# Optimization experiments

Hardware: AMD Instinct MI355X
Metric: run time of the kernel (lower is better)

The kernel has to match this reference:

```python
import jax, jax.numpy as jnp
from jax import lax

D_MODEL = 1024
BATCH = 4
SEQ = 4096
DEPTH = 2

GRID_W = 64
CTX_LEN = 256
EPS = 1e-6
ROPE_BASE = 10000.0

CONV_CH = 256
CONV_K = 31
RET_HEADS = 4
RET_DK = 64
RET_DV = 64
RET_CHUNK = 64
MLA_HEADS = 8
MLA_Q_RANK = 256
MLA_KV_RANK = 128
MLA_NOPE = 64
MLA_ROPE = 32
MLA_V = 64
D_MIX = CONV_CH + RET_HEADS * RET_DV + MLA_HEADS * MLA_V
PROJ_SIZES = (2 * CONV_CH, RET_HEADS * RET_DK, RET_HEADS * RET_DK, RET_HEADS * RET_DV, RET_HEADS * RET_DV,
              MLA_Q_RANK, MLA_KV_RANK, MLA_ROPE)
D_IN = 2 * CONV_CH + 2 * RET_HEADS * RET_DK + 2 * RET_HEADS * RET_DV + MLA_Q_RANK + MLA_KV_RANK + MLA_ROPE
D_FF = ((8 * D_MODEL // 3 + 255) // 256) * 256
ATTN_BLOCK = 128


def rmsnorm(x, g):
    xf = x.astype(jnp.float32)
    y = xf * lax.rsqrt(jnp.mean(xf * xf, axis=-1, keepdims=True) + EPS)
    return (y * g.astype(jnp.float32)).astype(x.dtype)


def layernorm(x, g, b):
    xf = x.astype(jnp.float32)
    mu = jnp.mean(xf, axis=-1, keepdims=True)
    var = jnp.mean(jnp.square(xf - mu), axis=-1, keepdims=True)
    y = (xf - mu) * lax.rsqrt(var + EPS)
    return (y * g.astype(jnp.float32) + b.astype(jnp.float32)).astype(x.dtype)


def modulate(h, shift, scale):
    return h * (1.0 + scale[:, None, :]) + shift[:, None, :]


def _rotate_half_axis(x, pos):
    f = x.shape[-1] // 2
    inv = ROPE_BASE ** (-jnp.arange(f, dtype=jnp.float32) / f)
    ang = pos.astype(jnp.float32)[:, None] * inv[None, :]
    cos = jnp.cos(ang)[None, :, None, :]
    sin = jnp.sin(ang)[None, :, None, :]
    xf = x.astype(jnp.float32)
    x1, x2 = xf[..., :f], xf[..., f:]
    return jnp.concatenate([x1 * cos - x2 * sin, x1 * sin + x2 * cos], axis=-1).astype(x.dtype)


def rope_2d(x, row, col):
    h = x.shape[-1] // 2
    return jnp.concatenate([_rotate_half_axis(x[..., :h], row), _rotate_half_axis(x[..., h:], col)], axis=-1)


def split_proj(p):
    B, T, _ = p.shape
    parts = []
    off = 0
    for s in PROJ_SIZES:
        parts.append(p[..., off:off + s])
        off += s
    a, q, k, v, g, cq, ckv, kr = parts
    q = q.reshape(B, T, RET_HEADS, RET_DK)
    k = k.reshape(B, T, RET_HEADS, RET_DK) * (RET_DK ** -0.5)
    v = v.reshape(B, T, RET_HEADS, RET_DV)
    return a, q, k, v, g, cq, ckv, kr


def conv_module(a, w_dw, b_dw, ln_g, ln_b):
    u, gt = jnp.split(a, 2, axis=-1)
    y = u * jax.nn.sigmoid(gt)
    y = lax.conv_general_dilated(y, w_dw[:, None, :], window_strides=(1,),
                                 padding=[(CONV_K // 2, CONV_K // 2)],
                                 dimension_numbers=('NWC', 'WIO', 'NWC'),
                                 feature_group_count=CONV_CH) + b_dw
    return jax.nn.silu(layernorm(y, ln_g, ln_b))


def retention_dir(q, k, v, log_g, s0, strict):
    B, T, H, DK = q.shape
    DV = v.shape[-1]
    C = RET_CHUNK
    N = T // C

    def chunks(t):
        return t.astype(jnp.float32).reshape(B, N, C, H, t.shape[-1]).transpose(1, 0, 3, 2, 4)

    qc, kc, vc = chunks(q), chunks(k), chunks(v)
    lg = log_g.astype(jnp.float32)[:, None]
    idx = jnp.arange(C, dtype=jnp.float32)
    diff = idx[:, None] - idx[None, :]
    mask = (diff > 0) if strict else (diff >= 0)
    dmat = jnp.where(mask[None], jnp.exp(lg[:, :, None] * jnp.maximum(diff, 0.0)[None]), 0.0)
    xi = jnp.exp(lg * (idx + 1.0))[:, :, None]
    zeta = jnp.exp(lg * (C - 1.0 - idx))[:, :, None]
    g_chunk = jnp.exp(lg * C)[:, :, None]

    def step(s, inp):
        qi, ki, vi = inp
        inner = jnp.einsum('bhcd,bhmd->bhcm', qi, ki) * dmat
        o = jnp.einsum('bhcm,bhmv->bhcv', inner, vi) + jnp.einsum('bhcd,bhdv->bhcv', qi, s) * xi
        s = s * g_chunk + jnp.einsum('bhmd,bhmv->bhdv', ki * zeta, vi)
        return s, o

    s, o = lax.scan(step, s0, (qc, kc, vc))
    o = o.transpose(1, 0, 3, 2, 4).reshape(B, T, H, DV)
    return o, s


def retention_bidir(q, k, v, log_g, s_fwd, s_bwd):
    o_f, sf = retention_dir(q, k, v, log_g[0], s_fwd, False)
    o_b, sb = retention_dir(q[:, ::-1], k[:, ::-1], v[:, ::-1], log_g[1], s_bwd, True)
    return o_f + o_b[:, ::-1], sf, sb


def retention_final_states(k, v, log_g):
    T = k.shape[1]
    pos = jnp.arange(T, dtype=jnp.float32)
    lg = log_g.astype(jnp.float32)
    wf = jnp.exp(lg[0][None, :] * (T - 1.0 - pos)[:, None])
    wb = jnp.exp(lg[1][None, :] * pos[:, None])
    kf = k.astype(jnp.float32)
    vf = v.astype(jnp.float32)
    sf = jnp.einsum('bthd,th,bthv->bhdv', kf, wf, vf)
    sb = jnp.einsum('bthd,th,bthv->bhdv', kf, wb, vf)
    return sf, sb


def head_groupnorm(o, g):
    B, T, H, DV = o.shape
    mu = jnp.mean(o, axis=-1, keepdims=True)
    var = jnp.mean(jnp.square(o - mu), axis=-1, keepdims=True)
    y = ((o - mu) * lax.rsqrt(var + EPS)).reshape(B, T, H * DV)
    return y * g.astype(jnp.float32)


def mla_q(cq, q_norm_g, w_uq, row, col):
    B, T, _ = cq.shape
    q = (rmsnorm(cq, q_norm_g) @ w_uq).reshape(B, T, MLA_HEADS, MLA_NOPE + MLA_ROPE)
    q_nope, q_rope = q[..., :MLA_NOPE], q[..., MLA_NOPE:]
    if row is not None:
        q_rope = rope_2d(q_rope, row, col)
    return jnp.concatenate([q_nope, q_rope], axis=-1)


def mla_kv(ckv, kr, kv_norm_g, w_ukv, row, col):
    B, T, _ = ckv.shape
    kv = (rmsnorm(ckv, kv_norm_g) @ w_ukv).reshape(B, T, MLA_HEADS, MLA_NOPE + MLA_V)
    k_nope, v = kv[..., :MLA_NOPE], kv[..., MLA_NOPE:]
    kr = kr[:, :, None, :]
    if row is not None:
        kr = rope_2d(kr, row, col)
    k = jnp.concatenate([k_nope, jnp.broadcast_to(kr, (B, T, MLA_HEADS, MLA_ROPE))], axis=-1)
    return k, v


def block_attention(q, k, v):
    B, T, H, dq = q.shape
    dv = v.shape[-1]
    nb = T // ATTN_BLOCK
    scale = dq ** -0.5
    qb = q.reshape(B, nb, ATTN_BLOCK, H, dq).transpose(1, 0, 2, 3, 4)

    def one(qi):
        s = jnp.einsum('bqhd,bkhd->bhqk', qi, k).astype(jnp.float32) * scale
        p = jax.nn.softmax(s, axis=-1).astype(v.dtype)
        return jnp.einsum('bhqk,bkhd->bqhd', p, v)

    o = lax.map(one, qb)
    return o.transpose(1, 0, 2, 3, 4).reshape(B, T, H * dv)


def mixer_out(a, o_ret, g, att, conv_w, conv_b, conv_ln_g, conv_ln_b, ret_gn_g, w_out):
    y_conv = conv_module(a, conv_w, conv_b, conv_ln_g, conv_ln_b)
    y_ret = head_groupnorm(o_ret, ret_gn_g).astype(g.dtype) * jax.nn.silu(g)
    return jnp.concatenate([y_conv, y_ret, att], axis=-1) @ w_out


def swiglu(h, w1, w2):
    u, gt = jnp.split(h @ w1, 2, axis=-1)
    return (jax.nn.silu(gt) * u) @ w2


def setup_inputs(seed: int = 0) -> dict:
    key = jax.random.key(seed)
    ks = iter(jax.random.split(key, 32))
    L = DEPTH

    def nrm(shape, scale):
        return jax.random.normal(next(ks), shape, jnp.float32) * scale

    def gain(n):
        return 1.0 + nrm((L, n), 0.02)

    base = jnp.log1p(-jnp.power(2.0, -5.0 - jnp.arange(RET_HEADS, dtype=jnp.float32)))
    return {
        "x": nrm((BATCH, SEQ, D_MODEL), 1.0),
        "c": nrm((BATCH, D_MODEL), 1.0),
        "ctx": nrm((BATCH, CTX_LEN, D_MODEL), 1.0),
        "c_ctx": nrm((D_MODEL,), 1.0),
        "mod_w": nrm((L, D_MODEL, 6 * D_MODEL), 0.5 * D_MODEL ** -0.5),
        "mod_b": nrm((L, 6 * D_MODEL), 0.02),
        "pre1_g": gain(D_MODEL),
        "post1_g": gain(D_MODEL),
        "pre2_g": gain(D_MODEL),
        "post2_g": gain(D_MODEL),
        "w_in": nrm((L, D_MODEL, D_IN), D_MODEL ** -0.5),
        "conv_w": nrm((L, CONV_K, CONV_CH), CONV_K ** -0.5),
        "conv_b": nrm((L, CONV_CH), 0.02),
        "conv_ln_g": gain(CONV_CH),
        "conv_ln_b": nrm((L, CONV_CH), 0.02),
        "ret_log_decay": base[None, None, :] * jnp.exp(nrm((L, 2, RET_HEADS), 0.1)),
        "ret_gn_g": gain(RET_HEADS * RET_DV),
        "mla_q_norm_g": gain(MLA_Q_RANK),
        "mla_w_uq": nrm((L, MLA_Q_RANK, MLA_HEADS * (MLA_NOPE + MLA_ROPE)), MLA_Q_RANK ** -0.5),
        "mla_kv_norm_g": gain(MLA_KV_RANK),
        "mla_w_ukv": nrm((L, MLA_KV_RANK, MLA_HEADS * (MLA_NOPE + MLA_V)), MLA_KV_RANK ** -0.5),
        "w_out": nrm((L, D_MIX, D_MODEL), D_MIX ** -0.5),
        "ffn_w_in": nrm((L, D_MODEL, 2 * D_FF), D_MODEL ** -0.5),
        "ffn_w_out": nrm((L, D_FF, D_MODEL), D_FF ** -0.5),
    }


def reference(x, c, ctx, c_ctx, mod_w, mod_b, pre1_g, post1_g, pre2_g, post2_g, w_in, conv_w, conv_b,
              conv_ln_g, conv_ln_b, ret_log_decay, ret_gn_g, mla_q_norm_g, mla_w_uq, mla_kv_norm_g, mla_w_ukv,
              w_out, ffn_w_in, ffn_w_out):
    B, T, _ = x.shape
    ROWS = T // GRID_W
    row = jnp.repeat(jnp.arange(ROWS, dtype=jnp.int32), GRID_W)
    col = jnp.tile(jnp.arange(GRID_W, dtype=jnp.int32), ROWS)
    xc = ctx
    for l in range(DEPTH):
        last = l == DEPTH - 1
        sh1, sc1, g1, sh2, sc2, g2 = jnp.split(jax.nn.silu(c) @ mod_w[l] + mod_b[l], 6, axis=-1)
        csh1, csc1, cg1, csh2, csc2, cg2 = jnp.split(jax.nn.silu(c_ctx)[None] @ mod_w[l] + mod_b[l], 6, axis=-1)

        pl = modulate(rmsnorm(x, pre1_g[l]), sh1, sc1) @ w_in[l]
        pc = modulate(rmsnorm(xc, pre1_g[l]), csh1, csc1) @ w_in[l]
        aL, qL, kL, vL, gL, cqL, ckvL, krL = split_proj(pl)
        aC, qC, kC, vC, gC, cqC, ckvC, krC = split_proj(pc)

        lgd = ret_log_decay[l]
        if last:
            sf, sb = retention_final_states(kC, vC, lgd)
        else:
            zeros = jnp.zeros((B, RET_HEADS, RET_DK, RET_DV), jnp.float32)
            oC_ret, sf, sb = retention_bidir(qC, kC, vC, lgd, zeros, zeros)
        oL_ret, _, _ = retention_bidir(rope_2d(qL, row, col), rope_2d(kL, row, col), vL, lgd, sf, sb)

        kmC, vmC = mla_kv(ckvC, krC, mla_kv_norm_g[l], mla_w_ukv[l], None, None)
        kmL, vmL = mla_kv(ckvL, krL, mla_kv_norm_g[l], mla_w_ukv[l], row, col)
        qmL = mla_q(cqL, mla_q_norm_g[l], mla_w_uq[l], row, col)
        attL = block_attention(qmL, jnp.concatenate([kmC, kmL], axis=1), jnp.concatenate([vmC, vmL], axis=1))

        yL = mixer_out(aL, oL_ret, gL, attL, conv_w[l], conv_b[l], conv_ln_g[l], conv_ln_b[l], ret_gn_g[l], w_out[l])
        x = x + g1[:, None, :] * rmsnorm(yL, post1_g[l])
        if not last:
            qmC = mla_q(cqC, mla_q_norm_g[l], mla_w_uq[l], None, None)
            attC = block_attention(qmC, kmC, vmC)
            yC = mixer_out(aC, oC_ret, gC, attC, conv_w[l], conv_b[l], conv_ln_g[l], conv_ln_b[l], ret_gn_g[l], w_out[l])
            xc = xc + cg1[:, None, :] * rmsnorm(yC, post1_g[l])

        hL = swiglu(modulate(rmsnorm(x, pre2_g[l]), sh2, sc2), ffn_w_in[l], ffn_w_out[l])
        x = x + g2[:, None, :] * rmsnorm(hL, post2_g[l])
        if not last:
            hC = swiglu(modulate(rmsnorm(xc, pre2_g[l]), csh2, csc2), ffn_w_in[l], ffn_w_out[l])
            xc = xc + cg2[:, None, :] * rmsnorm(hC, post2_g[l])
    return x
```

## Files before the change

### kernel.hip

```cpp
#include <hip/hip_runtime.h>
#include <hip/hip_cooperative_groups.h>
#include <stdint.h>
#include <cstdio>
namespace cg = cooperative_groups;

typedef unsigned short bf16_t;
typedef __attribute__((ext_vector_type(8))) short bf16x8;
typedef __attribute__((ext_vector_type(16))) float f32x16;
typedef __attribute__((ext_vector_type(4))) unsigned u32x4;

#define DEV __device__ __forceinline__
#define MFMA(a, b, c) __builtin_amdgcn_mfma_f32_32x32x16_bf16((a), (b), (c), 0, 0, 0)

constexpr int DM = 1024;
constexpr int NB = 4;
constexpr int SEQ = 4096;
constexpr int CTXL = 256;
constexpr int NL = NB * SEQ;
constexpr int NC = NB * CTXL;
constexpr int MR = NL + NC;
constexpr int DIN = 1952;
constexpr int PST = 2048;
constexpr int DFF = 2816;
constexpr int SKV = CTXL + SEQ;
constexpr float EPSF = 1e-6f;

constexpr size_t WT_WIN = 0;
constexpr size_t WT_WOUT = WT_WIN + (size_t)2048 * 1024 * 2;
constexpr size_t WT_FIN = WT_WOUT + (size_t)1024 * 1024 * 2;
constexpr size_t WT_FOUT = WT_FIN + (size_t)5632 * 1024 * 2;
constexpr size_t WT_UQ = WT_FOUT + (size_t)1024 * 2816 * 2;
constexpr size_t WT_UKV = WT_UQ + (size_t)1024 * 256 * 2;
constexpr size_t OFF_MODV = WT_UKV + (size_t)1024 * 128 * 2;
constexpr size_t OFF_TAB16 = OFF_MODV + (size_t)2 * 5 * 6144 * 4;
constexpr size_t OFF_TAB8 = OFF_TAB16 + (size_t)64 * 16 * 8;
constexpr size_t OFF_XC = OFF_TAB8 + (size_t)64 * 8 * 8;
constexpr size_t OFF_R1 = OFF_XC + (size_t)NC * DM * 4;
constexpr size_t OFF_P = OFF_R1;
constexpr size_t OFF_KTF = OFF_P + (size_t)MR * PST * 2;
constexpr size_t OFF_KTB = OFF_KTF + (size_t)256 * MR * 2;
constexpr size_t OFF_VRT = OFF_KTB + (size_t)256 * MR * 2;
constexpr size_t OFF_ACT = OFF_R1;
constexpr size_t R1_SIZE = (size_t)MR * DFF * 2;
constexpr size_t OFF_R2 = OFF_R1 + R1_SIZE;
constexpr size_t OFF_ST = OFF_R2;
constexpr size_t OFF_QM = OFF_ST + (size_t)2 * 4 * 4 * 68 * 4096 * 2;
constexpr size_t OFF_QC = OFF_QM + (size_t)NB * 8 * SEQ * 96 * 2;
constexpr size_t OFF_KM = OFF_QC + (size_t)NB * 8 * CTXL * 96 * 2;
constexpr size_t OFF_VT = OFF_KM + (size_t)NB * 8 * SKV * 96 * 2;
constexpr size_t R2_SIZE = (OFF_VT + (size_t)NB * 8 * 64 * SKV * 2) - OFF_R2;
constexpr size_t OFF_Y = OFF_R2;
constexpr size_t OFF_ABUF = OFF_R2 + (size_t)MR * DM * 2;
constexpr size_t OFF_UBUF = OFF_ABUF;
static_assert((size_t)2 * 4 * 4 * 68 * 4096 * 4 <= (size_t)MR * DM * 2, "UBUF");
constexpr size_t OFF_CAT = OFF_R2 + R2_SIZE;
constexpr size_t WS_TOTAL = OFF_CAT + (size_t)MR * DM * 2;
static_assert(OFF_VRT + (size_t)256 * MR * 2 <= OFF_R1 + R1_SIZE, "R1 overflow");
static_assert(OFF_ABUF + (size_t)MR * DM * 2 <= OFF_R2 + R2_SIZE, "R2 overflow");
constexpr size_t OFF_BAR = WS_TOTAL;
static_assert(OFF_BAR + 16384 <= (size_t)256 * 1024 * 1024, "ws overflow");

struct Params {
  const float *x, *c, *ctx, *c_ctx, *mod_w, *mod_b, *pre1_g, *post1_g, *pre2_g, *post2_g, *w_in, *conv_w, *conv_b,
      *conv_ln_g, *conv_ln_b, *ret_log_decay, *ret_gn_g, *mla_q_norm_g, *mla_w_uq, *mla_kv_norm_g, *mla_w_ukv, *w_out,
      *ffn_w_in, *ffn_w_out;
  float* out;
  unsigned char* ws;
  int ph_lo, ph_hi;
};

typedef __bf16 bf16v2_t __attribute__((ext_vector_type(2)));
typedef float f32v2_t __attribute__((ext_vector_type(2)));
DEV unsigned cvtpk(float lo, float hi) {
  f32v2_t v = {lo, hi};
  bf16v2_t b = __builtin_convertvector(v, bf16v2_t);
  return __builtin_bit_cast(unsigned, b);
}
DEV int otid() {
  int t;
  asm volatile("v_mov_b32 %0, %1" : "=v"(t) : "v"((int)threadIdx.x));
  return t;
}
DEV float bf2f(bf16_t u) { return __uint_as_float(((unsigned)u) << 16); }
DEV float bflo(unsigned u) { return __uint_as_float(u << 16); }
DEV float bfhi(unsigned u) { return __uint_as_float(u & 0xffff0000u); }
DEV float siluf(float x) { return x / (1.f + __expf(-x)); }
DEV float wave_sum(float v) {
  v += __shfl_xor(v, 32);
  v += __shfl_xor(v, 16);
  v += __shfl_xor(v, 8);
  v += __shfl_xor(v, 4);
  v += __shfl_xor(v, 2);
  v += __shfl_xor(v, 1);
  return v;
}
DEV int nloc(int reg, int hh) { return (reg & 3) + 8 * (reg >> 2) + 4 * hh; }
DEV void zero16(f32x16& a) {
#pragma unroll
  for (int i = 0; i < 16; i++) a[i] = 0.f;
}

DEV void gemm_main(const bf16_t* __restrict__ A, int lda, const bf16_t* __restrict__ Bt, int ldb, int nk, int m0,
                   int n0, unsigned char* smem, f32x16 (&acc)[2][2]) {
  const int tid = otid(), lane = tid & 63, w = tid >> 6;
  const int wm = w & 1, wn = w >> 1, r = lane & 31, hh = lane >> 5;
  const int lc = tid & 7, lr = tid >> 3;
  const bf16_t* ga = A + (size_t)(m0 + lr) * lda + lc * 8;
  const bf16_t* gb = Bt + (size_t)(n0 + lr) * ldb + lc * 8;
  const size_t sa32 = (size_t)32 * lda, sb32 = (size_t)32 * ldb;
  uint4 xa0, xa1, xa2, xa3, xb0, xb1, xb2, xb3;
  uint4 ya0, ya1, ya2, ya3, yb0, yb1, yb2, yb3;
#define GLOAD(P, ko)                                  \
  P##a0 = *(const uint4*)(ga + (ko));                 \
  P##a1 = *(const uint4*)(ga + sa32 + (ko));          \
  P##a2 = *(const uint4*)(ga + 2 * sa32 + (ko));      \
  P##a3 = *(const uint4*)(ga + 3 * sa32 + (ko));      \
  P##b0 = *(const uint4*)(gb + (ko));                 \
  P##b1 = *(const uint4*)(gb + sb32 + (ko));          \
  P##b2 = *(const uint4*)(gb + 2 * sb32 + (ko));      \
  P##b3 = *(const uint4*)(gb + 3 * sb32 + (ko));
#define LWRITE(P, buf)                                              \
  *(uint4*)(smem + (buf) * 16384 + wofs) = P##a0;                   \
  *(uint4*)(smem + (buf) * 16384 + wofs + 4096) = P##a1;            \
  *(uint4*)(smem + (buf) * 16384 + wofs + 8192) = P##a2;            \
  *(uint4*)(smem + (buf) * 16384 + wofs + 12288) = P##a3;           \
  *(uint4*)(smem + 32768 + (buf) * 16384 + wofs) = P##b0;           \
  *(uint4*)(smem + 32768 + (buf) * 16384 + wofs + 4096) = P##b1;    \
  *(uint4*)(smem + 32768 + (buf) * 16384 + wofs + 8192) = P##b2;    \
  *(uint4*)(smem + 32768 + (buf) * 16384 + wofs + 12288) = P##b3;
#define FRAG(s, A0, A1, B0, B1)                                   \
  {                                                               \
    const int ch = ((2 * (s) + hh) ^ rsw) << 4;                   \
    A0 = *(const bf16x8*)(cB + aoff + ch);                        \
    A1 = *(const bf16x8*)(cB + aoff + 4096 + ch);                 \
    B0 = *(const bf16x8*)(cA + boff + ch);                        \
    B1 = *(const bf16x8*)(cA + boff + 4096 + ch);                 \
  }
#define MM(A0, A1, B0, B1)                \
  acc[0][0] = MFMA(A0, B0, acc[0][0]);    \
  acc[0][1] = MFMA(A0, B1, acc[0][1]);    \
  acc[1][0] = MFMA(A1, B0, acc[1][0]);    \
  acc[1][1] = MFMA(A1, B1, acc[1][1]);
#define COMPUTE(buf)                                              \
// ... 131 lines not shown
        *(uint2*)(dst + 16 * q) = v;
      }
    }
}
DEV void stage_transposed(f32x16 (&acc)[2][2], float sc0, float sc1, unsigned char* smem) {
  const int lane = otid() & 63, w = otid() >> 6;
  const int wm = w & 1, wn = w >> 1, r = lane & 31, hh = lane >> 5;
#pragma unroll
  for (int ni = 0; ni < 2; ni++)
#pragma unroll
    for (int mi = 0; mi < 2; mi++) {
      const float sc = mi ? sc1 : sc0;
      unsigned char* dst = smem + (wn * 64 + ni * 32 + 4 * hh) * 272 + (wm * 64 + mi * 32 + r) * 2;
#pragma unroll
      for (int rg = 0; rg < 16; rg += 2) {
        const unsigned u = cvtpk(acc[ni][mi][rg] * sc, acc[ni][mi][rg + 1] * sc);
        const int o0 = ((rg & 3) + 8 * (rg >> 2)) * 272;
        *(bf16_t*)(dst + o0) = (bf16_t)(u & 0xffff);
        *(bf16_t*)(dst + o0 + 272) = (bf16_t)(u >> 16);
      }
    }
}
DEV void flush_tile(bf16_t* dst, size_t ld, unsigned char* smem) {
  const int tid = otid();
#pragma unroll
  for (int i = 0; i < 8; i++) {
    const int idx = tid + 256 * i;
    const int row = idx >> 4, ch = idx & 15;
    const uint4 v = *(const uint4*)(smem + row * 272 + ch * 16);
    *(uint4*)(dst + (size_t)row * ld + ch * 8) = v;
  }
}

DEV void epi_win(const Params& p, int l, f32x16 (&acc)[2][2], int m0, int n0, unsigned char* smem) {
  const int lane = otid() & 63, w = otid() >> 6;
  const int wm = w & 1, wn = w >> 1, r = lane & 31, hh = lane >> 5;
  bf16_t* P = (bf16_t*)(p.ws + OFF_P);
  const float2* tab16 = (const float2*)(p.ws + OFF_TAB16);
  const float2* tab8 = (const float2*)(p.ws + OFF_TAB8);
  const bool isq = n0 >= 512 && n0 < 768, isk = n0 >= 768 && n0 < 1024, isv = n0 >= 1024 && n0 < 1280;
  if (isq || isk || n0 == 1920) {
#pragma unroll
    for (int ni = 0; ni < 2; ni++)
#pragma unroll
      for (int mi = 0; mi < 2; mi++) {
        const int nt0 = n0 + wn * 64 + ni * 32;
        const int m = m0 + wm * 64 + mi * 32 + r;
        const bool lat = m < NL;
        const int t = m & 4095;
        if (n0 == 1920) {
          if (nt0 == 1920 && lat) {
#pragma unroll
            for (int g = 0; g < 2; g++) {
              const int pos = g ? (t & 63) : (t >> 6);
#pragma unroll
              for (int e = 0; e < 4; e++) {
                const int rg = 8 * g + e;
                const float2 cs = tab8[pos * 8 + e + 4 * hh];
                const float x1 = acc[ni][mi][rg], x2 = acc[ni][mi][rg + 4];
                acc[ni][mi][rg] = x1 * cs.x - x2 * cs.y;
                acc[ni][mi][rg + 4] = x1 * cs.y + x2 * cs.x;
              }
            }
          }
        } else {
          if (lat) {
            const int pos = ((nt0 >> 5) & 1) ? (t & 63) : (t >> 6);
#pragma unroll
            for (int rg = 0; rg < 8; rg++) {
              const int i = (rg & 3) + 8 * (rg >> 2) + 4 * hh;
              const float2 cs = tab16[pos * 16 + i];
              const float x1 = acc[ni][mi][rg], x2 = acc[ni][mi][rg + 8];
              acc[ni][mi][rg] = x1 * cs.x - x2 * cs.y;
              acc[ni][mi][rg + 8] = x1 * cs.y + x2 * cs.x;
            }
          }
          if (isk) {
#pragma unroll
            for (int i = 0; i < 16; i++) acc[ni][mi][i] *= 0.125f;
          }
        }
      }
  }
  if (!isv) {
    stage_rowmajor(acc, smem);
    __syncthreads();
    flush_tile(P + (size_t)m0 * PST + n0, PST, smem);
    __syncthreads();
  }
  if (isk) {
    const float* lgd = p.ret_log_decay + l * 8;
    const int hk = ((n0 - 768) >> 6) + wn;
    const float lf = lgd[hk], lb = lgd[4 + hk];
    const int j0 = (m0 + wm * 64 + r) & 63;
    stage_transposed(acc, __expf(lf * (float)(63 - j0)), __expf(lf * (float)(63 - ((j0 + 32) & 63))), smem);
    __syncthreads();
    flush_tile((bf16_t*)(p.ws + OFF_KTF) + (size_t)(n0 - 768) * MR + m0, MR, smem);
    __syncthreads();
    stage_transposed(acc, __expf(lb * (float)j0), __expf(lb * (float)((j0 + 32) & 63)), smem);
    __syncthreads();
    flush_tile((bf16_t*)(p.ws + OFF_KTB) + (size_t)(n0 - 768) * MR + m0, MR, smem);
    __syncthreads();
  }
  if (isv) {
    stage_transposed(acc, 1.f, 1.f, smem);
    __syncthreads();
    flush_tile((bf16_t*)(p.ws + OFF_VRT) + (size_t)(n0 - 1024) * MR + m0, MR, smem);
    __syncthreads();
  }
}

DEV void row_scales(const bf16_t* A, int lda, int K, int m0, unsigned char* smem, float& rs0, float& rs1) {
  const int tid = otid(), lane = tid & 63, w = tid >> 6;
  const int wm = w & 1, r = lane & 31;
  const int row = tid >> 1, half = tid & 1;
  const uint4* ptr = (const uint4*)(A + (size_t)(m0 + row) * lda + half * (K / 2));
  float ss = 0.f;
  uint4 ub[16];
#pragma unroll
  for (int i = 0; i < 16; i++) ub[i] = ptr[i < K / 16 ? i : 0];
#pragma unroll
  for (int i = 0; i < 16; i++) {
    if (i >= K / 16) break;
    const uint4 u = ub[i];
    float a;
    a = bflo(u.x); ss += a * a; a = bfhi(u.x); ss += a * a;
    a = bflo(u.y); ss += a * a; a = bfhi(u.y); ss += a * a;
    a = bflo(u.z); ss += a * a; a = bfhi(u.z); ss += a * a;
    a = bflo(u.w); ss += a * a; a = bfhi(u.w); ss += a * a;
  }
  ss += __shfl_xor(ss, 1);
  float* sf = (float*)smem;
  if (half == 0) sf[row] = rsqrtf(ss / (float)K + EPSF);
  __syncthreads();
  rs0 = sf[wm * 64 + r];
  rs1 = sf[wm * 64 + 32 + r];
  __syncthreads();
}

DEV void mla_q_tile(const Params& p, int mt, int nt, unsigned char* smem) {
  const int lane = otid() & 63, w = otid() >> 6;
  const int wm = w & 1, wn = w >> 1, r = lane & 31, hh = lane >> 5;
  const bf16_t* P = (const bf16_t*)(p.ws + OFF_P);
  const int m0 = mt * 128, n0 = nt * 128;
  float rs[2];
  row_scales(P + 1536, PST, 256, m0, smem, rs[0], rs[1]);
  f32x16 acc[2][2];
  gemm_main(P + 1536, PST, (const bf16_t*)(p.ws + WT_UQ), 256, 4, m0, n0, smem, acc);
  const float2* tab8 = (const float2*)(p.ws + OFF_TAB8);
  bf16_t* QM = (bf16_t*)(p.ws + OFF_QM);
  bf16_t* QC = (bf16_t*)(p.ws + OFF_QC);
  const float qscale = 0.10206207261596575f * 1.4426950408889634f;
#pragma unroll
  for (int ni = 0; ni < 2; ni++)
#pragma unroll
    for (int mi = 0; mi < 2; mi++) {
      const int hq = nt, off = wn * 64 + ni * 32;
      if (off >= 96) continue;
      const int m = m0 + wm * 64 + mi * 32 + r;
      const bool lat = m < NL;
      const int t = m & 4095;
      f32x16 v = acc[ni][mi];
      const float sc = rs[mi] * qscale;
#pragma unroll
      for (int i = 0; i < 16; i++) v[i] *= sc;
      if (off == 64 && lat) {
#pragma unroll
        for (int g = 0; g < 2; g++) {
          const int pos = g ? (t & 63) : (t >> 6);
#pragma unroll
          for (int e = 0; e < 4; e++) {
            const int rg = 8 * g + e;
            const float2 cs = tab8[pos * 8 + e + 4 * hh];
            const float x1 = v[rg], x2 = v[rg + 4];
            v[rg] = x1 * cs.x - x2 * cs.y;
            v[rg + 4] = x1 * cs.y + x2 * cs.x;
          }
        }
      }
      bf16_t* dst;
      if (lat) {
        const int b = m >> 12;
        dst = QM + ((size_t)(b * 8 + hq) * SEQ + t) * 96 + off + 4 * hh;
      } else {
        const int mc = m - NL;
        const int b = mc >> 8, s = mc & 255;
        dst = QC + ((size_t)(b * 8 + hq) * CTXL + s) * 96 + off + 4 * hh;
      }
#pragma unroll
      for (int q = 0; q < 4; q++) store4(dst + 8 * q, v[4 * q], v[4 * q + 1], v[4 * q + 2], v[4 * q + 3]);
    }
}

DEV void mla_kv_tile(const Params& p, int mt, int nt, unsigned char* smem) {
  const int tid = otid(), lane = tid & 63, w = tid >> 6;
  const int wm = w & 1, wn = w >> 1, r = lane & 31, hh = lane >> 5;
  const bf16_t* P = (const bf16_t*)(p.ws + OFF_P);
  bf16_t* KM = (bf16_t*)(p.ws + OFF_KM);
  bf16_t* VT = (bf16_t*)(p.ws + OFF_VT);
  const int m0 = mt * 128, n0 = nt * 128;
  const int hk = nt;
  {
    const int row = tid >> 1, half = tid & 1;
    const int m = m0 + row;
    int b, spos;
    if (m < NL) { b = m >> 12; spos = CTXL + (m & 4095); } else { const int mc = m - NL; b = mc >> 8; spos = mc & 255; }
    const uint4* src = (const uint4*)(P + (size_t)m * PST + 1920 + half * 16);
    uint4* dst = (uint4*)(KM + ((size_t)(b * 8 + hk) * SKV + spos) * 96 + 64 + half * 16);
    const uint4 a = src[0], c = src[1];
    dst[0] = a;
    dst[1] = c;
  }
  float rs[2];
  row_scales(P + 1792, PST, 128, m0, smem, rs[0], rs[1]);
  f32x16 acc[2][2];
  gemm_main(P + 1792, PST, (const bf16_t*)(p.ws + WT_UKV), 128, 2, m0, n0, smem, acc);
#pragma unroll
  for (int ni = 0; ni < 2; ni++)
#pragma unroll
    for (int mi = 0; mi < 2; mi++) {
      const int m = m0 + wm * 64 + mi * 32 + r;
      int b, spos;
      if (m < NL) { b = m >> 12; spos = CTXL + (m & 4095); } else { const int mc = m - NL; b = mc >> 8; spos = mc & 255; }
      f32x16 v = acc[ni][mi];
#pragma unroll
      for (int i = 0; i < 16; i++) v[i] *= rs[mi];
      if (wn == 0) {
        bf16_t* dst = KM + ((size_t)(b * 8 + hk) * SKV + spos) * 96 + ni * 32 + 4 * hh;
#pragma unroll
        for (int q = 0; q < 4; q++) store4(dst + 8 * q, v[4 * q], v[4 * q + 1], v[4 * q + 2], v[4 * q + 3]);
      } else {
        bf16_t* dst = VT + ((size_t)(b * 8 + hk) * 64 + ni * 32) * SKV + spos;
#pragma unroll
        for (int rg = 0; rg < 16; rg += 2) {
          const unsigned u = cvtpk(v[rg], v[rg + 1]);
          const size_t o0 = (size_t)nloc(rg, hh) * SKV;
          dst[o0] = (bf16_t)(u & 0xffff);
          dst[o0 + SKV] = (bf16_t)(u >> 16);
        }
      }
    }
}

template <int QT>
DEV void attn_task(const Params& p, int b, int hq, int q0, bool isctx, int nkeys, unsigned char* smem) {
  const int tid = otid(), lane = tid & 63, w = tid >> 6;
  const int r = lane & 31, hh = lane >> 5;
  const bf16_t* Qb = isctx ? (const bf16_t*)(p.ws + OFF_QC) + (size_t)(b * 8 + hq) * CTXL * 96
                           : (const bf16_t*)(p.ws + OFF_QM) + (size_t)(b * 8 + hq) * SEQ * 96;
  const bf16_t* Kb = (const bf16_t*)(p.ws + OFF_KM) + (size_t)(b * 8 + hq) * SKV * 96;
  const bf16_t* Vb = (const bf16_t*)(p.ws + OFF_VT) + (size_t)(b * 8 + hq) * 64 * SKV;
  bf16_t* CAT = (bf16_t*)(p.ws + OFF_CAT);
  const int qw0 = q0 + w * (32 * QT);
  bf16x8 qf[QT][6];
#pragma unroll
  for (int qt = 0; qt < QT; qt++)
#pragma unroll
    for (int s = 0; s < 6; s++) qf[qt][s] = *(const bf16x8*)(Qb + (size_t)(qw0 + qt * 32 + r) * 96 + 16 * s + 8 * hh);
  f32x16 O[2][QT];
  float mrow[QT], lrow[QT];
#pragma unroll
  for (int qt = 0; qt < QT; qt++) {
    zero16(O[0][qt]);
    zero16(O[1][qt]);
    mrow[qt] = -1e30f;
    lrow[qt] = 0.f;
  }
  const int vdv0 = tid >> 3, vc = tid & 7;
  const int kap = (r & 0x13) | ((r & 4) << 1) | ((r & 8) >> 1);
  const int ntiles = nkeys >> 6;
  uint4 rk0, rk1, rk2, rv0, rv1;
  const bf16_t* vg0 = Vb + (size_t)vdv0 * SKV + vc * 8;
  const bf16_t* vg1 = Vb + (size_t)(vdv0 + 32) * SKV + vc * 8;
  {
    const uint4* kg = (const uint4*)(Kb);
    rk0 = kg[tid];
    rk1 = kg[tid + 256];
    rk2 = kg[tid + 512];
    rv0 = *(const uint4*)(vg0);
    rv1 = *(const uint4*)(vg1);
  }
  int kwo0, kwo1, kwo2;
  {
    int ci = tid, key = ci / 12, c = ci - key * 12;
    kwo0 = key * 208 + c * 16;
    ci = tid + 256; key = ci / 12; c = ci - key * 12;
    kwo1 = key * 208 + c * 16;
    ci = tid + 512; key = ci / 12; c = ci - key * 12;
    kwo2 = key * 208 + c * 16;
  }
  const int vwo = vdv0 * 128 + ((vc ^ ((vdv0 >> 1) & 7)) << 4);
  *(uint4*)(smem + kwo0) = rk0;
  *(uint4*)(smem + kwo1) = rk1;
  *(uint4*)(smem + kwo2) = rk2;
  *(uint4*)(smem + 13312 + vwo) = rv0;
  *(uint4*)(smem + 13312 + vwo + 4096) = rv1;
#pragma unroll
  for (int qt = 0; qt < QT; qt++)
#pragma unroll
// ... 118 lines not shown
  const int rowbase = chunk_rowbase(b, cidx);
  const bf16_t* VRT = (const bf16_t*)(p.ws + OFF_VRT);
  const bf16_t* KTF = (const bf16_t*)(p.ws + OFF_KTF);
  const bf16_t* KTB = (const bf16_t*)(p.ws + OFF_KTB);
  float* UB = (float*)(p.ws + OFF_UBUF);
  const bf16_t* arow = VRT + (size_t)(h * 64 + dvh * 32 + r) * MR + rowbase + 8 * hh;
  const size_t boff = (size_t)(h * 64 + dkh * 32 + r) * MR + rowbase + 8 * hh;
  bf16x8 va[4], kf[4], kb[4];
#pragma unroll
  for (int s = 0; s < 4; s++) {
    va[s] = *(const bf16x8*)(arow + 16 * s);
    kf[s] = *(const bf16x8*)(KTF + boff + 16 * s);
    kb[s] = *(const bf16x8*)(KTB + boff + 16 * s);
  }
  f32x16 uf, ub;
  zero16(uf);
  zero16(ub);
#pragma unroll
  for (int s = 0; s < 4; s++) {
    uf = MFMA(va[s], kf[s], uf);
    ub = MFMA(va[s], kb[s], ub);
  }
#pragma unroll
  for (int dir = 0; dir < 2; dir++) {
    float* Up = UB + ((((size_t)dir * 4 + b) * 4 + h) * 68 + cidx) * 4096 + (dvh * 32) * 64 + dkh * 32 + r;
#pragma unroll
    for (int rg = 0; rg < 16; rg++) Up[nloc(rg, hh) * 64] = dir == 0 ? uf[rg] : ub[rg];
  }
}

DEV void ret_scan_elem(const Params& p, int l) {
  const int gid = blockIdx.x * 256 + otid();
  const float* __restrict__ UB = (const float*)(p.ws + OFF_UBUF);
  bf16_t* __restrict__ ST = (bf16_t*)(p.ws + OFF_ST);
  for (int idx = gid; idx < 32 * 4096; idx += gridDim.x * 256) {
    const int e = idx & 4095, dbh = idx >> 12;
    const int dir = dbh >> 4, h = dbh & 3;
    const float g64 = __expf(p.ret_log_decay[l * 8 + dir * 4 + h] * 64.f);
    const float* Up = UB + (size_t)dbh * 68 * 4096 + e;
    bf16_t* Sp = ST + (size_t)dbh * 68 * 4096 + e;
    float u[68];
#pragma unroll
    for (int c = 0; c < 68; c++) u[c] = Up[(size_t)c * 4096];
    float sv[68];
    float S = 0.f;
    if (dir == 0) {
#pragma unroll
      for (int c = 0; c < 68; c++) {
        sv[c] = S;
        S = S * g64 + u[c];
      }
    } else {
#pragma unroll
      for (int c = 3; c >= 0; c--) {
        sv[c] = S;
        S = S * g64 + u[c];
      }
#pragma unroll
      for (int c = 67; c >= 4; c--) {
        sv[c] = S;
        S = S * g64 + u[c];
      }
    }
#pragma unroll
    for (int c = 0; c < 68; c++) Sp[(size_t)c * 4096] = (bf16_t)(cvtpk(sv[c], sv[c]) & 0xffff);
  }
}

DEV void ret_out_task(const Params& p, int l, int b, int cidx, int hp) {
  const int lane = otid() & 63, w = otid() >> 6;
  const int r = lane & 31, hh = lane >> 5;
  const int h = hp * 2 + (w >> 1), jh = w & 1;
  const int rowbase = chunk_rowbase(b, cidx);
  const bf16_t* P = (const bf16_t*)(p.ws + OFF_P);
  const bf16_t* VRT = (const bf16_t*)(p.ws + OFF_VRT);
  const bf16_t* ST = (const bf16_t*)(p.ws + OFF_ST);
  bf16_t* CAT = (bf16_t*)(p.ws + OFF_CAT);
  const int kap = (r & 0x13) | ((r & 4) << 1) | ((r & 8) >> 1);
  const int j = jh * 32 + r;
  const size_t mrow = (size_t)(rowbase + j);
  bf16x8 qf[4];
#pragma unroll
  for (int s = 0; s < 4; s++) qf[s] = *(const bf16x8*)(P + mrow * PST + 512 + h * 64 + 16 * s + 8 * hh);
  bf16x8 vfr[4][2];
#pragma unroll
  for (int ks = 0; ks < 4; ks++)
#pragma unroll
    for (int dvt = 0; dvt < 2; dvt++)
      vfr[ks][dvt] = *(const bf16x8*)(VRT + (size_t)(h * 64 + dvt * 32 + r) * MR + rowbase + 16 * ks + 8 * hh);
  f32x16 X[2];
  zero16(X[0]);
  zero16(X[1]);
#pragma unroll
  for (int mt = 0; mt < 2; mt++)
#pragma unroll
    for (int s = 0; s < 4; s++) {
      const bf16x8 kf = *(const bf16x8*)(P + (size_t)(rowbase + mt * 32 + kap) * PST + 768 + h * 64 + 16 * s + 8 * hh);
      X[mt] = MFMA(kf, qf[s], X[mt]);
    }
  const float lf = p.ret_log_decay[l * 8 + h], lb = p.ret_log_decay[l * 8 + 4 + h];
#pragma unroll
  for (int mt = 0; mt < 2; mt++)
#pragma unroll
    for (int rg = 0; rg < 16; rg++) {
      const int mkey = mt * 32 + (rg & 3) + 4 * ((rg >> 2) & 1) + 8 * hh + 16 * (rg >> 3);
      const int d = j - mkey;
      const float wgt = d >= 0 ? __expf(lf * (float)d) : __expf(lb * (float)(-d));
      X[mt][rg] *= wgt;
    }
  bf16x8 xw[4];
#pragma unroll
  for (int ks = 0; ks < 4; ks++) {
    const int mt = ks >> 1, o = 8 * (ks & 1);
    u32x4 u;
    u.x = cvtpk(X[mt][o + 0], X[mt][o + 1]);
    u.y = cvtpk(X[mt][o + 2], X[mt][o + 3]);
    u.z = cvtpk(X[mt][o + 4], X[mt][o + 5]);
    u.w = cvtpk(X[mt][o + 6], X[mt][o + 7]);
    xw[ks] = __builtin_bit_cast(bf16x8, u);
  }
  f32x16 O[2];
  zero16(O[0]);
  zero16(O[1]);
#pragma unroll
  for (int ks = 0; ks < 4; ks++)
#pragma unroll
    for (int dvt = 0; dvt < 2; dvt++) {
      O[dvt] = MFMA(vfr[ks][dvt], xw[ks], O[dvt]);
    }
#pragma unroll
  for (int dir = 0; dir < 2; dir++) {
    const bf16_t* Sp = ST + ((((size_t)dir * 4 + b) * 4 + h) * 68 + cidx) * 4096;
    f32x16 T[2];
    zero16(T[0]);
    zero16(T[1]);
#pragma unroll
    for (int s = 0; s < 4; s++)
#pragma unroll
      for (int dvt = 0; dvt < 2; dvt++) {
        const bf16x8 sf = *(const bf16x8*)(Sp + (dvt * 32 + r) * 64 + 16 * s + 8 * hh);
        T[dvt] = MFMA(sf, qf[s], T[dvt]);
      }
    const float xi = dir == 0 ? __expf(lf * (float)(j + 1)) : __expf(lb * (float)(64 - j));
#pragma unroll
    for (int i = 0; i < 16; i++) {
      O[0][i] += xi * T[0][i];
      O[1][i] += xi * T[1][i];
    }
  }
  float s1 = 0.f;
#pragma unroll
  for (int i = 0; i < 16; i++) s1 += O[0][i] + O[1][i];
  s1 += __shfl_xor(s1, 32);
  const float mu = s1 * (1.f / 64.f);
  float s2 = 0.f;
#pragma unroll
  for (int i = 0; i < 16; i++) {
    const float a = O[0][i] - mu, c = O[1][i] - mu;
    s2 += a * a + c * c;
  }
  s2 += __shfl_xor(s2, 32);
  const float rstd = rsqrtf(s2 * (1.f / 64.f) + EPSF);
  const float* gn = p.ret_gn_g + l * 256;
#pragma unroll
  for (int dvt = 0; dvt < 2; dvt++)
#pragma unroll
    for (int q = 0; q < 4; q++) {
      const int col = h * 64 + dvt * 32 + 8 * q + 4 * hh;
      const float4 gg = *(const float4*)(gn + col);
      const uint2 gt = *(const uint2*)(P + mrow * PST + 1280 + col);
      const float o0 = (O[dvt][4 * q + 0] - mu) * rstd * gg.x * siluf(bflo(gt.x));
      const float o1 = (O[dvt][4 * q + 1] - mu) * rstd * gg.y * siluf(bfhi(gt.x));
      const float o2 = (O[dvt][4 * q + 2] - mu) * rstd * gg.z * siluf(bflo(gt.y));
      const float o3 = (O[dvt][4 * q + 3] - mu) * rstd * gg.w * siluf(bfhi(gt.y));
      store4(CAT + mrow * DM + 256 + col, o0, o1, o2, o3);
    }
}

DEV void conv_task(const Params& p, int l, int ct, unsigned char* smem) {
  const int tid = otid(), lane = tid & 63, w = tid >> 6;
  const int c = tid;
  const int rowbase = ct * 32;
  int s0, s1;
  if (rowbase < NL) { s0 = rowbase & ~4095; s1 = s0 + 4096; } else { s0 = NL + ((rowbase - NL) & ~255); s1 = s0 + 256; }
  const bf16_t* P = (const bf16_t*)(p.ws + OFF_P);
  bf16_t* CAT = (bf16_t*)(p.ws + OFF_CAT);
  float* glu = (float*)smem;
  uint4 uu[8], gg[8];
#pragma unroll
  for (int i = 0; i < 8; i++) {
    int idx = tid + 256 * i;
    idx = idx < 62 * 32 ? idx : 62 * 32 - 1;
    const int tp = idx >> 5, ch = idx & 31;
    const int row = rowbase - 15 + tp;
    const int rc = row < s0 ? s0 : (row >= s1 ? s1 - 1 : row);
    uu[i] = *(const uint4*)(P + (size_t)rc * PST + ch * 8);
    gg[i] = *(const uint4*)(P + (size_t)rc * PST + 256 + ch * 8);
  }
#pragma unroll
  for (int i = 0; i < 8; i++) {
    const int idx = tid + 256 * i;
    const int tp = idx >> 5, ch = idx & 31;
    const int row = rowbase - 15 + tp;
    const bool valid = (row >= s0) && (row < s1);
    const float vm = valid ? 1.f : 0.f;
    float4 o0, o1;
    o0.x = vm * bflo(uu[i].x) / (1.f + __expf(-bflo(gg[i].x)));
    o0.y = vm * bfhi(uu[i].x) / (1.f + __expf(-bfhi(gg[i].x)));
    o0.z = vm * bflo(uu[i].y) / (1.f + __expf(-bflo(gg[i].y)));
    o0.w = vm * bfhi(uu[i].y) / (1.f + __expf(-bfhi(gg[i].y)));
    o1.x = vm * bflo(uu[i].z) / (1.f + __expf(-bflo(gg[i].z)));
    o1.y = vm * bfhi(uu[i].z) / (1.f + __expf(-bfhi(gg[i].z)));
    o1.z = vm * bflo(uu[i].w) / (1.f + __expf(-bflo(gg[i].w)));
    o1.w = vm * bfhi(uu[i].w) / (1.f + __expf(-bfhi(gg[i].w)));
    if (idx < 62 * 32) {
      *(float4*)(glu + tp * 256 + ch * 8) = o0;
      *(float4*)(glu + tp * 256 + ch * 8 + 4) = o1;
    }
  }
  float wj[31];
#pragma unroll
  for (int j = 0; j < 31; j++) wj[j] = p.conv_w[(size_t)(l * 31 + j) * 256 + c];
  float acc[32];
#pragma unroll
  for (int t = 0; t < 32; t++) acc[t] = 0.f;
  __syncthreads();
#pragma unroll
  for (int tp = 0; tp < 62; tp++) {
    const float gv = glu[tp * 256 + c];
#pragma unroll
    for (int t = 0; t < 32; t++) {
      const int j = tp - t;
      if (j >= 0 && j <= 30) acc[t] += wj[j] * gv;
    }
  }
  __syncthreads();
  float* yb = (float*)smem;
  const float bias = p.conv_b[l * 256 + c];
#pragma unroll
  for (int t = 0; t < 32; t++) yb[t * 256 + c] = acc[t] + bias;
  __syncthreads();
  const float4 lg = *(const float4*)(p.conv_ln_g + l * 256 + lane * 4);
  const float4 lb = *(const float4*)(p.conv_ln_b + l * 256 + lane * 4);
#pragma unroll
  for (int i = 0; i < 8; i++) {
    const int t = w * 8 + i;
    const float4 v = *(const float4*)(yb + t * 256 + lane * 4);
    const float mu = wave_sum(v.x + v.y + v.z + v.w) * (1.f / 256.f);
    const float a0 = v.x - mu, a1 = v.y - mu, a2 = v.z - mu, a3 = v.w - mu;
    const float var = wave_sum(a0 * a0 + a1 * a1 + a2 * a2 + a3 * a3) * (1.f / 256.f);
    const float rstd = rsqrtf(var + EPSF);
    store4(CAT + (size_t)(rowbase + t) * DM + lane * 4, siluf(a0 * rstd * lg.x + lb.x), siluf(a1 * rstd * lg.y + lb.y),
           siluf(a2 * rstd * lg.z + lb.z), siluf(a3 * rstd * lg.w + lb.w));
  }
  __syncthreads();
}

DEV void row_phase(const Params& p, int nrows, const float* xs_lat, const float* xs_ctx, const bf16_t* Y,
                   const float* post_g, const float* modL, int gate_chunk, float* xd_lat, float* xd_ctx,
                   const float* pre_g, const float* modN, int sh_chunk, int sc_chunk, bf16_t* Abuf) {
  const int lane = otid() & 63, w = otid() >> 6;
  for (int pr = blockIdx.x * 4 + w; pr < (nrows >> 1); pr += gridDim.x * 4) {
    const int m = pr * 2;
    const int mb = m < NL ? (m >> 12) : 4;
    const float* xs = m < NL ? xs_lat + (size_t)m * DM : xs_ctx + (size_t)(m - NL) * DM;
    float4 xv[2][4];
#pragma unroll
    for (int u = 0; u < 2; u++)
#pragma unroll
      for (int i = 0; i < 4; i++) xv[u][i] = *(const float4*)(xs + (size_t)u * DM + lane * 4 + 256 * i);
    float4 pgv[4], gtv[4], prg[4], shv[4], scv[4];
    if (pre_g) {
#pragma unroll
      for (int i = 0; i < 4; i++) {
        const int col = lane * 4 + 256 * i;
        prg[i] = *(const float4*)(pre_g + col);
        shv[i] = *(const float4*)(modN + (size_t)mb * 6144 + sh_chunk * 1024 + col);
        scv[i] = *(const float4*)(modN + (size_t)mb * 6144 + sc_chunk * 1024 + col);
      }
    }
    if (Y) {
      uint2 yu[2][4];
#pragma unroll
      for (int u = 0; u < 2; u++)
#pragma unroll
        for (int i = 0; i < 4; i++) yu[u][i] = *(const uint2*)(Y + (size_t)(m + u) * DM + lane * 4 + 256 * i);
#pragma unroll
      for (int i = 0; i < 4; i++) {
        const int col = lane * 4 + 256 * i;
        pgv[i] = *(const float4*)(post_g + col);
        gtv[i] = *(const float4*)(modL + (size_t)mb * 6144 + gate_chunk * 1024 + col);
      }
      float4 yv[2][4];
      float ss[2] = {0.f, 0.f};
#pragma unroll
      for (int u = 0; u < 2; u++)
#pragma unroll
        for (int i = 0; i < 4; i++) {
          const uint2 q = yu[u][i];
          yv[u][i] = make_float4(bflo(q.x), bfhi(q.x), bflo(q.y), bfhi(q.y));
          ss[u] += yv[u][i].x * yv[u][i].x + yv[u][i].y * yv[u][i].y + yv[u][i].z * yv[u][i].z + yv[u][i].w * yv[u][i].w;
        }
      ss[0] = wave_sum(ss[0]);
      ss[1] = wave_sum(ss[1]);
#pragma unroll
      for (int u = 0; u < 2; u++) {
        const float rsy = rsqrtf(ss[u] * (1.f / 1024.f) + EPSF);
#pragma unroll
        for (int i = 0; i < 4; i++) {
          const float4 pg = pgv[i];
          const float4 gt = gtv[i];
          xv[u][i].x += gt.x * (yv[u][i].x * rsy * pg.x);
          xv[u][i].y += gt.y * (yv[u][i].y * rsy * pg.y);
          xv[u][i].z += gt.z * (yv[u][i].z * rsy * pg.z);
          xv[u][i].w += gt.w * (yv[u][i].w * rsy * pg.w);
        }
      }
    }
// ... 273 lines not shown
      const int nret = (last ? 64 : 68) * 4 * 2;
      const int total = nq + nkv + nret;
      for (int t = bid; t < total; t += nb) {
        if (t < nq) mla_q_tile(p, t % MT_ACT, t / MT_ACT, smem);
        else if (t < nq + nkv) { const int u = t - nq; mla_kv_tile(p, u % MT_ALL, u / MT_ALL, smem); }
        else {
          const int u = t - nq - nkv;
          const int hp = u & 1, bb = (u >> 1) & 3, cc = u >> 3;
          ret_out_task(p, l, bb, last ? cc + 4 : cc, hp);
        }
      }
    } break;
    case 3: {
      const int nlat = 32 * (SEQ / ATT_QB);
      const int nctx = last ? 0 : 32 * (CTXL / ATT_QB);
      const int total = nlat + nctx;
      for (int t = bid; t < total; t += nb) {
        if (t < nlat) {
          const int bh = t % 32, qb = t / 32;
          attn_task<ATT_QT>(p, bh >> 3, bh & 7, qb * ATT_QB, false, SKV, smem);
        } else {
          const int u = t - nlat;
          const int bh = u % 32, qb = u / 32;
          attn_task<ATT_QT>(p, bh >> 3, bh & 7, qb * ATT_QB, true, CTXL, smem);
        }
      }
    } break;
    case 4: {
      const int total = MT_ACT * 8;
      for (int t = bid; t < total; t += nb) {
        const int mt = t % MT_ACT, nt = t / MT_ACT;
        f32x16 acc[2][2];
        gemm_main((const bf16_t*)(p.ws + OFF_CAT), DM, (const bf16_t*)(p.ws + WT_WOUT), DM, 16, mt * 128, nt * 128, smem, acc);
        epi_plain(acc, YB, DM, mt * 128, nt * 128, smem);
      }
    } break;
    case 5: {
      const float* ml = modv + (size_t)l * 5 * 6144;
      row_phase(p, last ? NL : MR, l == 0 ? p.x : p.out, l == 0 ? p.ctx : XC, YB, p.post1_g + l * DM, ml, 2, p.out, XC,
                p.pre2_g + l * DM, ml, 3, 4, ABUF);
    } break;
    case 6: {
      const int total = MT_ACT * 44;
      for (int t = bid; t < total; t += nb) {
        const int mt = t % MT_ACT, nt = t / MT_ACT;
        f32x16 acc[2][2];
        gemm_main(ABUF, DM, (const bf16_t*)(p.ws + WT_FIN), DM, 16, mt * 128, nt * 128, smem, acc);
        epi_swiglu(acc, (bf16_t*)(p.ws + OFF_ACT), mt * 128, nt * 128, smem);
      }
    } break;
    case 7: {
      const int total = MT_ACT * 8;
      for (int t = bid; t < total; t += nb) {
        const int mt = t % MT_ACT, nt = t / MT_ACT;
        f32x16 acc[2][2];
        gemm_main((const bf16_t*)(p.ws + OFF_ACT), DFF, (const bf16_t*)(p.ws + WT_FOUT), DFF, 44, mt * 128, nt * 128, smem, acc);
        epi_plain(acc, YB, DM, mt * 128, nt * 128, smem);
      }
    } break;
    case 8: {
      const float* ml = modv + (size_t)l * 5 * 6144;
      if (!last) {
        for (int t = bid; t < WC_TOTAL; t += nb) wconv_dispatch(p, 1, t, smem);
        const float* mn = modv + (size_t)(l + 1) * 5 * 6144;
        row_phase(p, MR, p.out, XC, YB, p.post2_g + l * DM, ml, 5, p.out, XC, p.pre1_g + (l + 1) * DM, mn, 0, 1, ABUF);
      } else {
        row_phase(p, NL, p.out, XC, YB, p.post2_g + l * DM, ml, 5, p.out, XC, nullptr, nullptr, 0, 0, nullptr);
      }
    } break;
  }
}

__global__ void __launch_bounds__(256, 2) mega_kernel(Params p) {
  __shared__ __attribute__((aligned(16))) unsigned char smem[65536];
  XcdBarrier xb;
  xb.bar = (unsigned*)(p.ws + OFF_BAR);
  xb.x = xb_xcc_id();
  xb.nloc = 0u;
  xb.nx = 0u;
  if (threadIdx.x == 0) (void)xb_add(&xb.bar[XB_XCNT(xb.x)], 1u);
  for (int ph = p.ph_lo; ph < p.ph_hi; ph++) {
    run_phase(p, ph, smem);
    if (ph + 1 < p.ph_hi) xcd_barrier(xb);
  }
}

extern "C" void kernel_launch(void* const* d_in, const int* in_sizes, int n_in, void* d_out, int out_size, void* d_ws,
                              size_t ws_size, hipStream_t stream) {
  static int grid_blocks = 0;
  if (!grid_blocks) {
    int dev = 0, cus = 0, per_cu = 0;
    hipGetDevice(&dev);
    hipDeviceGetAttribute(&cus, hipDeviceAttributeMultiprocessorCount, dev);
    hipOccupancyMaxActiveBlocksPerMultiprocessor(&per_cu, mega_kernel, 256, 0);
    if (per_cu > 2) per_cu = 2;
    if (per_cu < 1) per_cu = 1;
    grid_blocks = cus * per_cu;
  }
  Params p{};
  const float** pp = (const float**)&p;
  for (int i = 0; i < 24; i++) pp[i] = (const float*)d_in[i];
  p.out = (float*)d_out;
  p.ws = (unsigned char*)d_ws;
#ifndef SPLIT_LAUNCH
#define SPLIT_LAUNCH 0
#endif
#if SPLIT_LAUNCH
  for (int ph = 0; ph < 22; ph++) {
    p.ph_lo = ph;
    p.ph_hi = ph + 1;
    void* args[] = {&p};
    hipError_t e = hipLaunchCooperativeKernel((void*)mega_kernel, dim3(grid_blocks), dim3(256), args, 0, stream);
    if (e != hipSuccess) fprintf(stderr, "cooperative launch failed: %s (grid %d)\n", hipGetErrorString(e), grid_blocks);
  }
#else
  p.ph_lo = 0;
  p.ph_hi = 22;
  hipMemsetAsync((unsigned char*)d_ws + OFF_BAR, 0, XCD_BAR_WORDS * 4, stream);
  void* args[] = {&p};
  hipError_t e = hipLaunchCooperativeKernel((void*)mega_kernel, dim3(grid_blocks), dim3(256), args, 0, stream);
  if (e != hipSuccess) fprintf(stderr, "cooperative launch failed: %s (grid %d)\n", hipGetErrorString(e), grid_blocks);
#endif
}

__global__ void __launch_bounds__(256, 2) regalloc_anchor_kernel(Params p) {
  __shared__ __attribute__((aligned(16))) unsigned char smem[65536];
  attn_task<ATT_QT>(p, blockIdx.x, blockIdx.y, 0, false, SKV, smem);
}
```

Baseline: 2.191 ms.

## Fuse MLA latent RMSNorm statistics into projection epilogue and hoist retention state loads

The input-projection GEMM epilogue now writes per-row partial sums of squares for the MLA q/kv latent columns to a workspace buffer. The MLA q and kv up-projection tiles read these partials instead of re-reading the latent rows to compute RMS scales, which removes a pass over global memory and a block sync. The retention output task issues its state-matrix fragment loads earlier so they overlap with other work, and the conv inner loop is unrolled through templates. This costs extra workspace, register pressure from holding prefetched fragments, and a small scattered store in the GEMM epilogue. A debug probe macro that is off by default is also added.

```diff
diff --git a/kernel.hip b/kernel.hip
--- a/kernel.hip
+++ b/kernel.hip
@@ -58,7 +58,8 @@
 static_assert(OFF_VRT + (size_t)256 * MR * 2 <= OFF_R1 + R1_SIZE, "R1 overflow");
 static_assert(OFF_ABUF + (size_t)MR * DM * 2 <= OFF_R2 + R2_SIZE, "R2 overflow");
 constexpr size_t OFF_BAR = WS_TOTAL;
-static_assert(OFF_BAR + 16384 <= (size_t)256 * 1024 * 1024, "ws overflow");
+constexpr size_t OFF_RSP = OFF_BAR + 16384;
+static_assert(OFF_RSP + (size_t)MR * 12 * 4 <= (size_t)256 * 1024 * 1024, "ws overflow");
 
 struct Params {
   const float *x, *c, *ctx, *c_ctx, *mod_w, *mod_b, *pre1_g, *post1_g, *pre2_g, *post2_g, *w_in, *conv_w, *conv_b,
@@ -356,6 +357,21 @@
         }
       }
   }
+  if (n0 >= 1536 && n0 < 1920) {
+    float* RSP = (float*)(p.ws + OFF_RSP);
+#pragma unroll
+    for (int ni = 0; ni < 2; ni++)
+#pragma unroll
+      for (int mi = 0; mi < 2; mi++) {
+        float ss = 0.f;
+#pragma unroll
+        for (int i = 0; i < 16; i++) ss += acc[ni][mi][i] * acc[ni][mi][i];
+        ss += __shfl_xor(ss, 32);
+        const int m = m0 + wm * 64 + mi * 32 + r;
+        const int slot = ((n0 - 1536) >> 5) + wn * 2 + ni;
+        if (hh == 0) RSP[(size_t)m * 12 + slot] = ss;
+      }
+  }
   if (!isv) {
     stage_rowmajor(acc, smem);
     __syncthreads();
@@ -417,10 +433,20 @@
   const int wm = w & 1, wn = w >> 1, r = lane & 31, hh = lane >> 5;
   const bf16_t* P = (const bf16_t*)(p.ws + OFF_P);
   const int m0 = mt * 128, n0 = nt * 128;
-  float rs[2];
-  row_scales(P + 1536, PST, 256, m0, smem, rs[0], rs[1]);
+  const float* RSP = (const float*)(p.ws + OFF_RSP);
+  float4 ra[2], rb[2];
+#pragma unroll
+  for (int mi = 0; mi < 2; mi++) {
+    const float* rp = RSP + (size_t)(m0 + wm * 64 + mi * 32 + r) * 12;
+    ra[mi] = *(const float4*)(rp);
+    rb[mi] = *(const float4*)(rp + 4);
+  }
   f32x16 acc[2][2];
   gemm_main(P + 1536, PST, (const bf16_t*)(p.ws + WT_UQ), 256, 4, m0, n0, smem, acc);
+  float rs[2];
+#pragma unroll
+  for (int mi = 0; mi < 2; mi++)
+    rs[mi] = rsqrtf((ra[mi].x + ra[mi].y + ra[mi].z + ra[mi].w + rb[mi].x + rb[mi].y + rb[mi].z + rb[mi].w) * (1.f / 256.f) + EPSF);
   const float2* tab8 = (const float2*)(p.ws + OFF_TAB8);
   bf16_t* QM = (bf16_t*)(p.ws + OFF_QM);
   bf16_t* QC = (bf16_t*)(p.ws + OFF_QC);
@@ -485,10 +511,15 @@
     dst[0] = a;
     dst[1] = c;
   }
-  float rs[2];
-  row_scales(P + 1792, PST, 128, m0, smem, rs[0], rs[1]);
+  const float* RSP = (const float*)(p.ws + OFF_RSP);
+  float4 rc[2];
+#pragma unroll
+  for (int mi = 0; mi < 2; mi++) rc[mi] = *(const float4*)(RSP + (size_t)(m0 + wm * 64 + mi * 32 + r) * 12 + 8);
   f32x16 acc[2][2];
   gemm_main(P + 1792, PST, (const bf16_t*)(p.ws + WT_UKV), 128, 2, m0, n0, smem, acc);
+  float rs[2];
+#pragma unroll
+  for (int mi = 0; mi < 2; mi++) rs[mi] = rsqrtf((rc[mi].x + rc[mi].y + rc[mi].z + rc[mi].w) * (1.f / 128.f) + EPSF);
 #pragma unroll
   for (int ni = 0; ni < 2; ni++)
 #pragma unroll
@@ -773,6 +804,15 @@
   bf16x8 qf[4];
 #pragma unroll
   for (int s = 0; s < 4; s++) qf[s] = *(const bf16x8*)(P + mrow * PST + 512 + h * 64 + 16 * s + 8 * hh);
+  bf16x8 sfr[2][4][2];
+#pragma unroll
+  for (int dir = 0; dir < 2; dir++) {
+    const bf16_t* Sp = ST + ((((size_t)dir * 4 + b) * 4 + h) * 68 + cidx) * 4096;
+#pragma unroll
+    for (int s = 0; s < 4; s++)
+#pragma unroll
+      for (int dvt = 0; dvt < 2; dvt++) sfr[dir][s][dvt] = *(const bf16x8*)(Sp + (dvt * 32 + r) * 64 + 16 * s + 8 * hh);
+  }
   bf16x8 vfr[4][2];
 #pragma unroll
   for (int ks = 0; ks < 4; ks++)
@@ -821,17 +861,13 @@
     }
 #pragma unroll
   for (int dir = 0; dir < 2; dir++) {
-    const bf16_t* Sp = ST + ((((size_t)dir * 4 + b) * 4 + h) * 68 + cidx) * 4096;
     f32x16 T[2];
     zero16(T[0]);
     zero16(T[1]);
 #pragma unroll
     for (int s = 0; s < 4; s++)
 #pragma unroll
-      for (int dvt = 0; dvt < 2; dvt++) {
-        const bf16x8 sf = *(const bf16x8*)(Sp + (dvt * 32 + r) * 64 + 16 * s + 8 * hh);
-        T[dvt] = MFMA(sf, qf[s], T[dvt]);
-      }
+      for (int dvt = 0; dvt < 2; dvt++) T[dvt] = MFMA(sfr[dir][s][dvt], qf[s], T[dvt]);
     const float xi = dir == 0 ? __expf(lf * (float)(j + 1)) : __expf(lb * (float)(64 - j));
 #pragma unroll
     for (int i = 0; i < 16; i++) {
@@ -866,6 +902,22 @@
       const float o3 = (O[dvt][4 * q + 3] - mu) * rstd * gg.w * siluf(bfhi(gt.y));
       store4(CAT + mrow * DM + 256 + col, o0, o1, o2, o3);
     }
+}
+
+template <int TP>
+DEV void conv_acc(float (&acc)[32], const float (&wj)[31], float gv) {
+#pragma unroll
+  for (int t = 0; t < 32; t++) {
+    const int j = TP - t;
+    if (j >= 0 && j <= 30) acc[t] += wj[j] * gv;
+  }
+}
+template <int TP>
+DEV void conv_all(float (&acc)[32], const float (&wj)[31], const float* glu, int c) {
+  if constexpr (TP < 62) {
+    conv_acc<TP>(acc, wj, glu[TP * 256 + c]);
+    conv_all<TP + 1>(acc, wj, glu, c);
+  }
 }
 
 DEV void conv_task(const Params& p, int l, int ct, unsigned char* smem) {
@@ -916,15 +968,7 @@
 #pragma unroll
   for (int t = 0; t < 32; t++) acc[t] = 0.f;
   __syncthreads();
-#pragma unroll
-  for (int tp = 0; tp < 62; tp++) {
-    const float gv = glu[tp * 256 + c];
-#pragma unroll
-    for (int t = 0; t < 32; t++) {
-      const int j = tp - t;
-      if (j >= 0 && j <= 30) acc[t] += wj[j] * gv;
-    }
-  }
+  conv_all<0>(acc, wj, glu, c);
   __syncthreads();
   float* yb = (float*)smem;
   const float bias = p.conv_b[l * 256 + c];
@@ -1364,6 +1408,9 @@
   for (int ph = p.ph_lo; ph < p.ph_hi; ph++) {
     run_phase(p, ph, smem);
     if (ph + 1 < p.ph_hi) xcd_barrier(xb);
+#ifdef PROBE_DUP_RAW
+    if (ph >= 2 && (ph - 2) % 10 == PROBE_DUP_RAW) { run_phase(p, ph, smem); xcd_barrier(xb); }
+#endif
   }
 }
 
```

New measurement: 2.109 ms. -3.7%, faster.
